# Kernel tuning notes

Hardware: AMD Instinct MI355X
Metric: run time of the kernel (lower is better)

Reference implementation:

```python
import jax, jax.numpy as jnp
from jax import lax
import numpy as np

D_MODEL = 1024
BATCH = 8
SEQ = 2048
DEPTH = 2

GRID_W = 64
CTX_LEN = 256
N_EVEN = (DEPTH + 1) // 2
N_ODD = DEPTH // 2

MLA_HEADS = 8
MLA_Q_RANK = 384
MLA_KV_RANK = 256
MLA_NOPE = 64
MLA_ROPE = 32
MLA_V = 64
MLA_QK = MLA_NOPE + MLA_ROPE
GQA_HEADS = 8
GQA_KV_HEADS = 2
GQA_DIM = 64
EVEN_SPLITS = (MLA_Q_RANK, MLA_KV_RANK, MLA_ROPE, GQA_HEADS * GQA_DIM,
               GQA_KV_HEADS * GQA_DIM, GQA_KV_HEADS * GQA_DIM)
EVEN_IN = sum(EVEN_SPLITS)
EVEN_MIX = MLA_HEADS * MLA_V + GQA_HEADS * GQA_DIM
MLSTM_HEADS = 8
MLSTM_QK = 64
MLSTM_V = 128
MLSTM_CONV = 3
MLSTM_CHUNK = 64
ODD_SPLITS = (2 * MLSTM_HEADS * MLSTM_QK, MLSTM_HEADS * MLSTM_V, MLSTM_HEADS * MLSTM_V, 4 * MLSTM_HEADS)
ODD_IN = sum(ODD_SPLITS)
D_FF = 2816
FFN_CONV = 3

Q_BLOCK = 128
ROPE_THETA = 10000.0
EPS = 1e-6


def rmsnorm(x, g):
    xf = x.astype(jnp.float32)
    y = xf * lax.rsqrt(jnp.mean(xf * xf, axis=-1, keepdims=True) + EPS)
    return (y * g.astype(jnp.float32)).astype(x.dtype)


def modulate(h, shift, scale):
    return h * (1 + scale) + shift


def split_cols(p, sizes):
    return jnp.split(p, np.cumsum(sizes)[:-1].tolist(), axis=-1)


def dwconv(x, w, b):
    width, T = w.shape[0], x.shape[1]
    left = (width - 1) // 2
    xp = jnp.pad(x, ((0, 0), (left, width - 1 - left), (0, 0)))
    return sum(xp[:, j:j + T] * w[j] for j in range(width)) + b


def axial_rope_tables(n_tokens, rot_dim):
    rows = n_tokens // GRID_W
    row = jnp.repeat(jnp.arange(rows), GRID_W).astype(jnp.float32)
    col = jnp.tile(jnp.arange(GRID_W), rows).astype(jnp.float32)
    n_freq = rot_dim // 4
    inv = ROPE_THETA ** (-jnp.arange(n_freq, dtype=jnp.float32) / n_freq)
    a_r, a_c = row[:, None] * inv, col[:, None] * inv
    ang = jnp.concatenate([a_r, a_r, a_c, a_c], axis=-1)
    return jnp.cos(ang), jnp.sin(ang)


def apply_rope(x, cos, sin):
    a1, a2, b1, b2 = jnp.split(x, 4, axis=-1)
    rot = jnp.concatenate([-a2, a1, -b2, b1], axis=-1)
    shape = (1, x.shape[1]) + (1,) * (x.ndim - 3) + (x.shape[-1],)
    return x * cos.reshape(shape).astype(x.dtype) + rot * sin.reshape(shape).astype(x.dtype)


def attend(q, k, v):
    B, T, G, R, dk = q.shape
    nb = T // Q_BLOCK
    scale = dk ** -0.5
    qb = jnp.moveaxis(q.reshape(B, nb, Q_BLOCK, G, R, dk), 1, 0)

    def block(qi):
        s = jnp.einsum('bqgrd,bsgd->bgrqs', qi, k).astype(jnp.float32) * scale
        p = jax.nn.softmax(s, axis=-1).astype(v.dtype)
        return jnp.einsum('bgrqs,bsgd->bqgrd', p, v)

    out = lax.map(block, qb)
    return jnp.moveaxis(out, 0, 1).reshape(B, T, G, R, v.shape[-1])


def mla_q(cq, g_qa, w_qb, g_q, rope):
    B, T, _ = cq.shape
    q = jnp.dot(rmsnorm(cq, g_qa), w_qb).reshape(B, T, MLA_HEADS, MLA_QK)
    q = rmsnorm(q, g_q)
    if rope is not None:
        q = jnp.concatenate([q[..., :MLA_NOPE], apply_rope(q[..., MLA_NOPE:], *rope)], axis=-1)
    return q[:, :, :, None, :]


def mla_kv(ckv, k_rope, g_kva, w_kvb, g_k, rope):
    B, T, _ = ckv.shape
    kv = jnp.dot(rmsnorm(ckv, g_kva), w_kvb).reshape(B, T, MLA_HEADS, MLA_NOPE + MLA_V)
    k_nope, v = kv[..., :MLA_NOPE], kv[..., MLA_NOPE:]
    k_pe = jnp.broadcast_to(k_rope[:, :, None, :], (B, T, MLA_HEADS, MLA_ROPE))
    k = rmsnorm(jnp.concatenate([k_nope, k_pe], axis=-1), g_k)
    if rope is not None:
        k = jnp.concatenate([k[..., :MLA_NOPE], apply_rope(k[..., MLA_NOPE:], *rope)], axis=-1)
    return k, v


def gqa_q(q, g_q, rope):
    B, T, _ = q.shape
    q = rmsnorm(q.reshape(B, T, GQA_HEADS, GQA_DIM), g_q)
    if rope is not None:
        q = apply_rope(q, *rope)
    return q.reshape(B, T, GQA_KV_HEADS, GQA_HEADS // GQA_KV_HEADS, GQA_DIM)


def gqa_kv(k, v, g_k, rope):
    B, T, _ = k.shape
    k = rmsnorm(k.reshape(B, T, GQA_KV_HEADS, GQA_DIM), g_k)
    if rope is not None:
        k = apply_rope(k, *rope)
    return k, v.reshape(B, T, GQA_KV_HEADS, GQA_DIM)


def even_mixer(h_lat, h_ctx, w_in, g_qa, w_qb, g_kva, w_kvb, g_mq, g_mk, g_gq, g_gk, w_out,
               rope_mla, rope_gqa, need_ctx_out):
    cq_l, ckv_l, kr_l, gq_l, gk_l, gv_l = split_cols(jnp.dot(h_lat, w_in), EVEN_SPLITS)
    cq_c, ckv_c, kr_c, gq_c, gk_c, gv_c = split_cols(jnp.dot(h_ctx, w_in), EVEN_SPLITS)
    ka_c, va_c = mla_kv(ckv_c, kr_c, g_kva, w_kvb, g_mk, None)
    ka_l, va_l = mla_kv(ckv_l, kr_l, g_kva, w_kvb, g_mk, rope_mla)
    kb_c, vb_c = gqa_kv(gk_c, gv_c, g_gk, None)
    kb_l, vb_l = gqa_kv(gk_l, gv_l, g_gk, rope_gqa)
    ka, va = jnp.concatenate([ka_c, ka_l], axis=1), jnp.concatenate([va_c, va_l], axis=1)
    kb, vb = jnp.concatenate([kb_c, kb_l], axis=1), jnp.concatenate([vb_c, vb_l], axis=1)

    def merge(o_a, o_b):
        B, T = o_a.shape[:2]
        return jnp.dot(jnp.concatenate([o_a.reshape(B, T, -1), o_b.reshape(B, T, -1)], axis=-1), w_out)

    out_lat = merge(attend(mla_q(cq_l, g_qa, w_qb, g_mq, rope_mla), ka, va),
                    attend(gqa_q(gq_l, g_gq, rope_gqa), kb, vb))
    out_ctx = None
    if need_ctx_out:
        out_ctx = merge(attend(mla_q(cq_c, g_qa, w_qb, g_mq, None), ka_c, va_c),
                        attend(gqa_q(gq_c, g_gq, None), kb_c, vb_c))
    return out_lat, out_ctx


def mlstm_inputs(h, w_in, conv_w, conv_b, gate_b):
    B, T, _ = h.shape
    qk, v, o, g = split_cols(jnp.dot(h, w_in), ODD_SPLITS)
    q, k = jnp.split(jax.nn.silu(dwconv(qk, conv_w, conv_b)), 2, axis=-1)

    def heads(t, d):
        return jnp.swapaxes(t.reshape(B, T, MLSTM_HEADS, d), 1, 2).astype(jnp.float32)

    g = (g + gate_b).astype(jnp.float32).reshape(B, T, 4, MLSTM_HEADS)
    g = jnp.transpose(g, (2, 0, 3, 1))
    gates = (g[0], jax.nn.log_sigmoid(g[1]), g[2], jax.nn.log_sigmoid(g[3]))
    return heads(q, MLSTM_QK), heads(k, MLSTM_QK) * MLSTM_QK ** -0.5, heads(v, MLSTM_V), o, gates


def mlstm_state_update(state, k, v, log_i, b):
    C, n, m = state
    b_last = b[..., -1]
    a = b_last[..., None] - b + log_i
    m_new = jnp.maximum(b_last + m, jnp.max(a, axis=-1))
    decay = jnp.exp(b_last + m - m_new)
    w = jnp.exp(a - m_new[..., None])
    C_new = decay[..., None, None] * C + jnp.einsum('bhs,bhsv,bhsd->bhvd', w, v, k)
    n_new = decay[..., None] * n + jnp.einsum('bhs,bhsd->bhd', w, k)
    return (C_new, n_new, m_new)


def mlstm_chunkwise(q, k, v, log_i, log_f, state0):
    B, H, T, dk = q.shape
    dv = v.shape[-1]
    L = MLSTM_CHUNK
    nc = T // L
    lower = jnp.tril(jnp.ones((L, L), dtype=bool))

    def chunks(t):
        return jnp.moveaxis(t.reshape((B, H, nc, L) + t.shape[3:]), 2, 0)

    def step(state, inp):
        C, n, m = state
        qc, kc, vc, ic, fc = inp
        b = jnp.cumsum(fc, axis=-1)
        logw = jnp.where(lower, b[..., :, None] - b[..., None, :] + ic[..., None, :], -jnp.inf)
        log_inter = b + m[..., None]
        m_t = jnp.maximum(log_inter, jnp.max(logw, axis=-1))
        w_inter = jnp.exp(log_inter - m_t)
        s = jnp.einsum('bhtd,bhsd->bhts', qc, kc) * jnp.exp(logw - m_t[..., None])
        num = w_inter[..., None] * jnp.einsum('bhvd,bhtd->bhtv', C, qc) + jnp.einsum('bhts,bhsv->bhtv', s, vc)
        den = w_inter * jnp.einsum('bhd,bhtd->bht', n, qc) + jnp.sum(s, axis=-1)
        h = num / jnp.maximum(jnp.abs(den), jnp.exp(-m_t))[..., None]
        return mlstm_state_update(state, kc, vc, ic, b), h

    state, h = lax.scan(step, state0, (chunks(q), chunks(k), chunks(v), chunks(log_i), chunks(log_f)))
    return jnp.moveaxis(h, 0, 2).reshape(B, H, T, dv), state


def mlstm_direction(q_l, k_l, v_l, li_l, lf_l, q_c, k_c, v_c, li_c, lf_c, need_ctx_out):
    B, H = q_l.shape[:2]
    state0 = (jnp.zeros((B, H, MLSTM_V, MLSTM_QK), jnp.float32),
              jnp.zeros((B, H, MLSTM_QK), jnp.float32),
              jnp.zeros((B, H), jnp.float32))
    if need_ctx_out:
        h_c, state_c = mlstm_chunkwise(q_c, k_c, v_c, li_c, lf_c, state0)
    else:
        h_c = None
        state_c = mlstm_state_update(state0, k_c, v_c, li_c, jnp.cumsum(lf_c, axis=-1))
    h_l, _ = mlstm_chunkwise(q_l, k_l, v_l, li_l, lf_l, state_c)
    return h_l, h_c


def odd_mixer(h_lat, h_ctx, w_in, conv_w, conv_b, gate_b, out_g, w_out, need_ctx_out):
    q_l, k_l, v_l, o_l, g_l = mlstm_inputs(h_lat, w_in, conv_w, conv_b, gate_b)
    q_c, k_c, v_c, o_c, g_c = mlstm_inputs(h_ctx, w_in, conv_w, conv_b, gate_b)

    def rev(t):
        return jnp.flip(t, axis=2)

    hf_l, hf_c = mlstm_direction(q_l, k_l, v_l, g_l[0], g_l[1], q_c, k_c, v_c, g_c[0], g_c[1], need_ctx_out)
    hb_l, hb_c = mlstm_direction(rev(q_l), rev(k_l), rev(v_l), rev(g_l[2]), rev(g_l[3]),
                                 rev(q_c), rev(k_c), rev(v_c), rev(g_c[2]), rev(g_c[3]), need_ctx_out)

    def readout(hf, hb, o):
        h = jnp.swapaxes(hf + rev(hb), 1, 2)
        B, T = h.shape[:2]
        h = rmsnorm(h, out_g).reshape(B, T, -1).astype(o.dtype)
        return jnp.dot(h * jax.nn.sigmoid(o), w_out)

    out_lat = readout(hf_l, hb_l, o_l)
    out_ctx = readout(hf_c, hb_c, o_c) if need_ctx_out else None
    return out_lat, out_ctx


def conv_ffn(h, w_up, conv_w, conv_b, w_down):
    gate, val = jnp.split(jnp.dot(h, w_up), 2, axis=-1)
    return jnp.dot(jax.nn.silu(dwconv(gate, conv_w, conv_b)) * val, w_down)


def setup_inputs(seed: int = 0) -> dict:
    key = jax.random.key(seed)
    keys = jax.random.split(key, 40)
    counter = iter(range(40))
    D = D_MODEL

    def nrm(shape, scale):
        return jax.random.normal(keys[next(counter)], shape, jnp.float32) * scale

    def gain(shape):
        return 1.0 + nrm(shape, 0.05)
# ... rest of the reference not shown
```

## Files before the change

kernel.hip:

```cpp
#include <hip/hip_runtime.h>
#include <hip/hip_cooperative_groups.h>
#include <cstdio>
namespace cg = cooperative_groups;

typedef unsigned short bf16_t;
using bf16x8 = __attribute__((ext_vector_type(8))) short;
using f32x16 = __attribute__((ext_vector_type(16))) float;
using f32x4 = __attribute__((ext_vector_type(4))) float;
#define DI __device__ __forceinline__
#define MFMA(a, b, c) __builtin_amdgcn_mfma_f32_32x32x16_bf16((a), (b), (c), 0, 0, 0)
#define MFMA16(a, b, c) __builtin_amdgcn_mfma_f32_16x16x32_bf16((a), (b), (c), 0, 0, 0)
#define LDS_BARRIER() do { asm volatile("s_waitcnt lgkmcnt(0)" ::: "memory"); __builtin_amdgcn_s_barrier(); asm volatile("" ::: "memory"); } while (0)
#define TID ((int)(threadIdx.x & 255))
#define HBI ((int)(threadIdx.x >> 8))

constexpr float EPSF = 1e-6f;
constexpr float LOG2E = 1.4426950408889634f;
constexpr int NTHREADS = 512;
constexpr int HB_SMEM = 73728;
constexpr int SMEM_ALL = 2 * HB_SMEM;
constexpr int GP = 72;
constexpr int CP = 132;
constexpr int ROWSS_OFF = 67584;

// ... 64 lines not shown
DI uint4 pack8(const float* v) { uint4 o; o.x = pack2(v[0], v[1]); o.y = pack2(v[2], v[3]); o.z = pack2(v[4], v[5]); o.w = pack2(v[6], v[7]); return o; }
DI void unpack8(uint4 u, float* v) { v[0] = bflo(u.x); v[1] = bfhi(u.x); v[2] = bflo(u.y); v[3] = bfhi(u.y); v[4] = bflo(u.z); v[5] = bfhi(u.z); v[6] = bflo(u.w); v[7] = bfhi(u.w); }
DI int crow(int reg, int h) { return (reg & 3) + 8 * (reg >> 2) + 4 * h; }
DI float sigmoidf_(float x) { return __builtin_amdgcn_rcpf(1.f + __expf(-x)); }
DI float siluf_(float x) { return x * __builtin_amdgcn_rcpf(1.f + __expf(-x)); }
DI float logsigmoidf_(float x) { return fminf(x, 0.f) - log1pf(__expf(-fabsf(x))); }
DI f32x16 zero16() { f32x16 z;
#pragma unroll
    for (int i = 0; i < 16; ++i) z[i] = 0.f; return z; }

DI void row_info(int m0, int& b, int& t0, bool& lat) {
    if (m0 < 16384) { b = m0 >> 11; t0 = m0 & 2047; lat = true; }
    else { int q = m0 - 16384; b = q >> 8; t0 = q & 255; lat = false; }
}

template <bool SS, bool HALO, class Epi>
DI void gemm_tile(const bf16_t* ap0, const bf16_t* ap1, const bf16_t* ap2, const bf16_t* ap3, unsigned mk0, unsigned mk1, unsigned mk2, unsigned mk3, const bf16_t* __restrict__ Bt, int ldb, int K, char* smem, Epi epi) {
    const int tid = TID, lane = tid & 63, w = tid >> 6, h = lane >> 5, r = lane & 31;
    const int wm = w >> 1, wn = w & 1;
    const int lr = tid >> 3, kc = tid & 7;
    ap0 += kc * 8; ap1 += kc * 8; ap2 += kc * 8; ap3 += kc * 8;
    const bf16_t* bp0 = Bt + (size_t)lr * ldb + kc * 8;
    const bf16_t* bp1 = bp0 + (size_t)32 * ldb; const bf16_t* bp2 = bp0 + (size_t)64 * ldb; const bf16_t* bp3 = bp0 + (size_t)96 * ldb;
    f32x16 acc00 = zero16(), acc01 = zero16(), acc10 = zero16(), acc11 = zero16();
    float ss0 = 0.f, ss1 = 0.f, ss2 = 0.f, ss3 = 0.f;
    uint4 ra0, ra1, ra2, ra3, rb0, rb1, rb2, rb3;
    const int nk = K >> 6;
#define GLOAD(k0) { ra0 = *(const uint4*)(ap0 + (k0)); ra1 = *(const uint4*)(ap1 + (k0)); ra2 = *(const uint4*)(ap2 + (k0)); ra3 = *(const uint4*)(ap3 + (k0)); \
                    rb0 = *(const uint4*)(bp0 + (k0)); rb1 = *(const uint4*)(bp1 + (k0)); rb2 = *(const uint4*)(bp2 + (k0)); rb3 = *(const uint4*)(bp3 + (k0)); }
#define SSQ(ssv, rv) { if (SS) { float f_[8]; unpack8(rv, f_); ssv += f_[0]*f_[0] + f_[1]*f_[1] + f_[2]*f_[2] + f_[3]*f_[3] + f_[4]*f_[4] + f_[5]*f_[5] + f_[6]*f_[6] + f_[7]*f_[7]; } }
#define MSK(rv, mk) { rv.x &= mk; rv.y &= mk; rv.z &= mk; rv.w &= mk; }
#define SWRITE(s_) { if (HALO) { MSK(ra0, mk0) MSK(ra1, mk1) MSK(ra2, mk2) MSK(ra3, mk3) } bf16_t* As_ = (bf16_t*)(smem + (s_) * 36864) + lr * GP + kc * 8; bf16_t* Bs_ = As_ + 128 * GP; \
                     *(uint4*)(As_) = ra0; *(uint4*)(As_ + 32 * GP) = ra1; *(uint4*)(As_ + 64 * GP) = ra2; *(uint4*)(As_ + 96 * GP) = ra3; \
                     *(uint4*)(Bs_) = rb0; *(uint4*)(Bs_ + 32 * GP) = rb1; *(uint4*)(Bs_ + 64 * GP) = rb2; *(uint4*)(Bs_ + 96 * GP) = rb3; \
                     SSQ(ss0, ra0) SSQ(ss1, ra1) SSQ(ss2, ra2) SSQ(ss3, ra3) }
    GLOAD(0) SWRITE(0) __syncthreads();
#pragma unroll 1
    for (int kt = 0; kt < nk; ++kt) {
        if (kt + 1 < nk) GLOAD((kt + 1) * 64)
        {
            const bf16_t* As = (const bf16_t*)(smem + (kt & 1) * 36864) + (wm * 64 + r) * GP + h * 8;
            const bf16_t* Bs = (const bf16_t*)(smem + (kt & 1) * 36864) + 128 * GP + (wn * 64 + r) * GP + h * 8;
#pragma unroll
            for (int ks = 0; ks < 4; ++ks) {
                const bf16x8 a0 = *(const bf16x8*)(As + ks * 16), a1 = *(const bf16x8*)(As + 32 * GP + ks * 16);
                const bf16x8 b0 = *(const bf16x8*)(Bs + ks * 16), b1 = *(const bf16x8*)(Bs + 32 * GP + ks * 16);
                acc00 = MFMA(a0, b0, acc00); acc01 = MFMA(a0, b1, acc01); acc10 = MFMA(a1, b0, acc10); acc11 = MFMA(a1, b1, acc11);
            }
        }
        if (kt + 1 < nk) SWRITE((kt + 1) & 1)
        __syncthreads();
    }
#undef GLOAD
#undef SWRITE
#undef SSQ
#undef MSK
    float* Cs = (float*)smem;
    {
        float* cb = Cs + (wm * 64 + 4 * h) * CP + wn * 64 + r;
#pragma unroll
        for (int g = 0; g < 16; ++g) {
            const int ro = (g & 3) + 8 * (g >> 2);
            cb[ro * CP] = acc00[g]; cb[ro * CP + 32] = acc01[g]; cb[(ro + 32) * CP] = acc10[g]; cb[(ro + 32) * CP + 32] = acc11[g];
        }
    }
    if (SS) {
        float* rowss = (float*)(smem + ROWSS_OFF);
        ss0 += __shfl_xor(ss0, 1); ss0 += __shfl_xor(ss0, 2); ss0 += __shfl_xor(ss0, 4);
        ss1 += __shfl_xor(ss1, 1); ss1 += __shfl_xor(ss1, 2); ss1 += __shfl_xor(ss1, 4);
        ss2 += __shfl_xor(ss2, 1); ss2 += __shfl_xor(ss2, 2); ss2 += __shfl_xor(ss2, 4);
        ss3 += __shfl_xor(ss3, 1); ss3 += __shfl_xor(ss3, 2); ss3 += __shfl_xor(ss3, 4);
        if (kc == 0) { rowss[lr] = ss0; rowss[lr + 32] = ss1; rowss[lr + 64] = ss2; rowss[lr + 96] = ss3; }
    }
    __syncthreads();
    epi((const float*)smem, (const float*)(smem + ROWSS_OFF));
    __syncthreads();
}


DI int g_row(int i) { return ((i * 8 + (int)(threadIdx.x >> 6)) * 8) + (int)((threadIdx.x & 63) >> 3); }
DI int b_perm(int row) { return ((row >> 5) & 1) * 128 + (row >> 6) * 32 + (row & 31); }
DI int g_chunk(int row) { return (int)(threadIdx.x & 7) ^ ((row >> 1) & 7); }
#define GLDS(g_, l_) __builtin_amdgcn_global_load_lds((const unsigned*)(g_), (unsigned*)(l_), 16, 0, 0)
template <class Epi>
DI void gemm256(const char* wsb, const bf16_t* a0p, const bf16_t* a1p, const bf16_t* a2p, const bf16_t* a3p,
                const bf16_t* b0p, const bf16_t* b1p, const bf16_t* b2p, const bf16_t* b3p, int K, char* smem_all, Epi epi) {
    const unsigned a0 = (unsigned)((const char*)a0p - wsb), a1 = (unsigned)((const char*)a1p - wsb), a2 = (unsigned)((const char*)a2p - wsb), a3 = (unsigned)((const char*)a3p - wsb);
    const unsigned b0 = (unsigned)((const char*)b0p - wsb), b1 = (unsigned)((const char*)b1p - wsb), b2 = (unsigned)((const char*)b2p - wsb), b3 = (unsigned)((const char*)b3p - wsb);
    const int lane = threadIdx.x & 63, wid = __builtin_amdgcn_readfirstlane(threadIdx.x >> 6), wr = wid >> 2, wc = wid & 3, fr = lane & 15, fq = lane >> 4;
    f32x4 acc[8][4];
#pragma unroll
    for (int m = 0; m < 8; ++m)
#pragma unroll
        for (int n = 0; n < 4; ++n) acc[m][n] = (f32x4){0.f, 0.f, 0.f, 0.f};
#define STAGE256(buf, k0) { char* sa_ = smem_all + (buf) * 65536 + wid * 1024; char* sb_ = sa_ + 32768; const char* wk_ = wsb + (size_t)(k0) * 2; \
        GLDS(wk_ + a0, sa_); GLDS(wk_ + a1, sa_ + 8192); GLDS(wk_ + a2, sa_ + 16384); GLDS(wk_ + a3, sa_ + 24576); \
        GLDS(wk_ + b0, sb_); GLDS(wk_ + b1, sb_ + 8192); GLDS(wk_ + b2, sb_ + 16384); GLDS(wk_ + b3, sb_ + 24576); }
    const int sw = (fr >> 1) & 7;
    const unsigned offA = (wr * 128 + fr) * 128, offB = 32768 + (wc * 64 + fr) * 128;
    const unsigned co0 = ((0 + fq) ^ sw) << 4, co1 = ((4 + fq) ^ sw) << 4;
    const unsigned lds0 = (unsigned)(size_t)smem_all;
    const int nt = K >> 6;
    STAGE256(0, 0)
    asm volatile("s_waitcnt vmcnt(0)" ::: "memory");
    __syncthreads();
#pragma unroll 1
    for (int t = 0; t < nt; ++t) {
        const int cur = t & 1;
        if (t + 1 < nt) STAGE256(cur ^ 1, (t + 1) * 64)
        const unsigned lb = lds0 + cur * 65536;
        const unsigned aA0 = lb + offA + co0, aA1 = lb + offA + co1, aB0 = lb + offB + co0, aB1 = lb + offB + co1;
        bf16x8 Bq0[4], Bq1[4], Aq0[2], Aq1[2];
#define DSR(dst, addr, off) asm volatile("ds_read_b128 %0, %1 offset:%2" : "=v"(dst) : "v"(addr), "n"(off) : "memory")
#define LDA2(dst, addr, mo) { DSR(dst[0], addr, (mo) * 2048); DSR(dst[1], addr, ((mo) + 1) * 2048); }
#define LDB4(dst, addr) { DSR(dst[0], addr, 0); DSR(dst[1], addr, 2048); DSR(dst[2], addr, 4096); DSR(dst[3], addr, 6144); }
#define WAIT_A(n, X) asm volatile("s_waitcnt lgkmcnt(" #n ")" : "+v"(X[0]), "+v"(X[1]) :: "memory")
#define WAIT_AB(n, X, Y) asm volatile("s_waitcnt lgkmcnt(" #n ")" : "+v"(X[0]), "+v"(X[1]), "+v"(Y[0]), "+v"(Y[1]), "+v"(Y[2]), "+v"(Y[3]) :: "memory")
#define MM8(Aq, Bq, mo) { _Pragma("unroll") for (int m = 0; m < 2; ++m) _Pragma("unroll") for (int n = 0; n < 4; ++n) acc[(mo) + m][n] = MFMA16(Bq[n], Aq[m], acc[(mo) + m][n]); }
        LDB4(Bq0, aB0) LDA2(Aq0, aA0, 0) LDA2(Aq1, aA0, 2)
        WAIT_AB(2, Aq0, Bq0);
        MM8(Aq0, Bq0, 0)
        LDA2(Aq0, aA0, 4)
        WAIT_A(2, Aq1);
        MM8(Aq1, Bq0, 2)
        LDA2(Aq1, aA0, 6) LDB4(Bq1, aB1)
        WAIT_A(6, Aq0);
        MM8(Aq0, Bq0, 4)
        LDA2(Aq0, aA1, 0)
        WAIT_A(6, Aq1);
        MM8(Aq1, Bq0, 6)
        LDA2(Aq1, aA1, 2)
        WAIT_AB(2, Aq0, Bq1);
        MM8(Aq0, Bq1, 0)
        LDA2(Aq0, aA1, 4)
        WAIT_A(2, Aq1);
        MM8(Aq1, Bq1, 2)
        LDA2(Aq1, aA1, 6)
        WAIT_A(2, Aq0);
        MM8(Aq0, Bq1, 4)
        WAIT_A(0, Aq1);
        MM8(Aq1, Bq1, 6)
#undef DSR
#undef LDA2
#undef LDB4
#undef WAIT_A
#undef WAIT_AB
#undef MM8
        asm volatile("s_waitcnt vmcnt(0)" ::: "memory");
        __syncthreads();
    }
#undef STAGE256
    int t_ = threadIdx.x;
    asm volatile("" : "+v"(t_));
    const int lane_ = t_ & 63, wid_ = t_ >> 6, wr_ = wid_ >> 2, wc_ = wid_ & 3, fr_ = lane_ & 15, fq_ = lane_ >> 4, hb_ = t_ >> 8;
#pragma unroll
    for (int p = 0; p < 2; ++p) {
        {
            float* Cs = (float*)(smem_all + wr_ * HB_SMEM) + fr_ * CP + wc_ * 32 + 4 * fq_;
#pragma unroll
            for (int m = 0; m < 8; ++m)
#pragma unroll
                for (int n = 0; n < 2; ++n) *(f32x4*)(Cs + (m * 16) * CP + n * 16) = acc[m][2 * p + n];
        }
        __syncthreads();
        epi((const float*)(smem_all + hb_ * HB_SMEM), hb_, p, t_ & 255);
        __syncthreads();
    }
}

DI void epi_store_bf16(const float* Cs, bf16_t* dst, int ld, int tid) {
#pragma unroll 2
    for (int j = 0; j < 8; ++j) {
        int c = tid + 256 * j, row = c >> 4, cc = c & 15;
        const float4* cp = (const float4*)(Cs + row * CP + cc * 8);
        float4 f0 = cp[0], f1 = cp[1];
        float v[8] = {f0.x, f0.y, f0.z, f0.w, f1.x, f1.y, f1.z, f1.w};
        *(uint4*)(dst + (size_t)row * ld + cc * 8) = pack8(v);
    }
}
DI void epi_resid(const float* Cs, const float* src, float* dst, const float* gate, int tid) {
#pragma unroll 4
    for (int j = 0; j < 16; ++j) {
        int c = tid + 256 * j, row = c >> 5, c4 = c & 31;
        float4 cv = *(const float4*)(Cs + row * CP + c4 * 4);
        float4 sv = *(const float4*)(src + (size_t)row * 1024 + c4 * 4);
        float4 gv = *(const float4*)(gate + c4 * 4);
        float4 o; o.x = sv.x + gv.x * cv.x; o.y = sv.y + gv.y * cv.y; o.z = sv.z + gv.z * cv.z; o.w = sv.w + gv.w * cv.w;
        *(float4*)(dst + (size_t)row * 1024 + c4 * 4) = o;
    }
}

DI int wsrc_col(int mode, int tn, int c) {
    if (mode == 0) return tn * 128 + c;
    if (mode == 1) {
        const int np = tn * 128;
        if (np < 512) return 672 + np + c;
        if (np < 640) return 1184 + np - 512 + c;
        if (np < 768) return 1312 + np - 640 + c;
        if (np < 1152) return np - 768 + c;
        if (np < 1408) return 384 + np - 1152 + c;
        return c < 32 ? 640 + c : -1;
    }
    if (mode == 2) return c < 96 ? tn * 96 + c : -1;
    return c < 64 ? 64 * tn + c : 2816 + 64 * tn + c - 64;
}
DI void wtile(const float* __restrict__ src, int Nsrc, const float* __restrict__ g, bf16_t* __restrict__ dst, int K, int k0, int tn, int mode, char* smem) {
    bf16_t* T = (bf16_t*)smem;
    const int tid = TID, lane = tid & 63, w = tid >> 6, rsub = lane >> 5, c4 = (lane & 31) * 4;
    int sc = wsrc_col(mode, tn, c4);
    if (sc >= Nsrc) sc = -1;
#pragma unroll 8
    for (int i = 0; i < 16; ++i) {
        const int rr = w * 32 + 2 * i + rsub;
        float4 v = make_float4(0.f, 0.f, 0.f, 0.f);
        if (sc >= 0) { v = *(const float4*)(src + (size_t)(k0 + rr) * Nsrc + sc); if (g) { const float gg = g[k0 + rr]; v.x *= gg; v.y *= gg; v.z *= gg; v.w *= gg; } }
        T[(c4 + 0) * 130 + rr] = f2bf(v.x);
        T[(c4 + 1) * 130 + rr] = f2bf(v.y);
        T[(c4 + 2) * 130 + rr] = f2bf(v.z);
        T[(c4 + 3) * 130 + rr] = f2bf(v.w);
    }
    __syncthreads();
#pragma unroll
    for (int j = 0; j < 8; ++j) {
        const int c = tid + 256 * j, n = c >> 4, kc = c & 15;
        const unsigned* s32 = (const unsigned*)(T + n * 130 + kc * 8);
        uint4 o; o.x = s32[0]; o.y = s32[1]; o.z = s32[2]; o.w = s32[3];
        *(uint4*)(dst + (size_t)(tn * 128 + n) * K + k0 + kc * 8) = o;
    }
    __syncthreads();
}

DI void mod_item(const Params& p, int item, char* smem) {
    const int tid = TID, lane = tid & 63, w = tid >> 6, hl = lane >> 5, cl = lane & 31;
    const int l = item / 192, n0 = (item % 192) * 32;
    float* sl = (float*)smem;
    for (int i = tid; i < 9216; i += 256) {
        int rr = i >> 10, k = i & 1023;
        float cv = rr < 8 ? p.c[rr * 1024 + k] : p.c_ctx[k];
        sl[i] = cv / (1.f + expf(-cv));
// ... 493 lines not shown
            const int nt = 2 * nt2 + sj, m0 = (2 * mt2 + si) * 128;
            const float* src; float* dst; int mb;
            if (m0 < 16384) { src = srcLat + (size_t)m0 * 1024; dst = dstLat + (size_t)m0 * 1024; mb = m0 >> 11; }
            else { src = srcCtx + (size_t)(m0 - 16384) * 1024; dst = dstCtx + (size_t)(m0 - 16384) * 1024; mb = 8; }
            epi_resid(Cs, src + nt * 128, dst + nt * 128, mod + (size_t)mb * 6144 + gate_idx * 1024 + nt * 128, tid);
        };
        const int r0 = g_row(0), r1 = g_row(1), r2 = g_row(2), r3 = g_row(3);
        const bf16_t* Ab = A + (size_t)mt2 * 256 * K;
        const bf16_t* Bb = W + (size_t)nt2 * 256 * K;
        gemm256(p.ws, Ab + (size_t)r0 * K + g_chunk(r0) * 8, Ab + (size_t)r1 * K + g_chunk(r1) * 8, Ab + (size_t)r2 * K + g_chunk(r2) * 8, Ab + (size_t)r3 * K + g_chunk(r3) * 8,
                Bb + (size_t)b_perm(r0) * K + g_chunk(r0) * 8, Bb + (size_t)b_perm(r1) * K + g_chunk(r1) * 8, Bb + (size_t)b_perm(r2) * K + g_chunk(r2) * 8, Bb + (size_t)b_perm(r3) * K + g_chunk(r3) * 8,
                K, smem_all, epi);
    }
    if (ctx_small) {
        char* smem = smem_all + HBI * HB_SMEM;
        for (int id0 = blockIdx.x * 2; id0 < 128; id0 += gridDim.x * 2) {
            const int id = id0 + HBI, nt = id >> 4, m0 = 16384 + (id & 15) * 128;
            auto epi = [&](const float* Cs, const float*) {
                epi_resid(Cs, srcCtx + (size_t)(m0 - 16384) * 1024 + nt * 128, dstCtx + (size_t)(m0 - 16384) * 1024 + nt * 128, mod + (size_t)8 * 6144 + gate_idx * 1024 + nt * 128, TID);
            };
            const bf16_t* Ar = A + (size_t)(m0 + (TID >> 3)) * K;
            gemm_tile<false, false>(Ar, Ar + (size_t)32 * K, Ar + (size_t)64 * K, Ar + (size_t)96 * K, 0u, 0u, 0u, 0u, W + (size_t)nt * 128 * K, K, K, smem, epi);
        }
    }
}

DI float4 conv4(float4 w0, float4 w1, float4 w2, float4 bb, float4 gm, float4 g0, float4 gp, float4 v) {
    float4 o;
    o.x = siluf_(w0.x * gm.x + w1.x * g0.x + w2.x * gp.x + bb.x) * v.x;
    o.y = siluf_(w0.y * gm.y + w1.y * g0.y + w2.y * gp.y + bb.y) * v.y;
    o.z = siluf_(w0.z * gm.z + w1.z * g0.z + w2.z * gp.z + bb.z) * v.z;
    o.w = siluf_(w0.w * gm.w + w1.w * g0.w + w2.w * gp.w + bb.w) * v.w;
    return o;
}
DI void halo_info(int mt, int& base, int& T, int& tstart) {
    int ti;
    if (mt < 136) { base = (mt / 17) * 2048; T = 2048; ti = mt % 17; }
    else { int q = mt - 136; base = 16384 + (q / 3) * 256; T = 256; ti = q % 3; }
    tstart = 126 * ti - 1;
}
DI const bf16_t* halo_ptr(const bf16_t* H, const bf16_t* Z, int mt2, int row) {
    int base, T, tstart; halo_info(2 * mt2 + (row >> 7), base, T, tstart);
    const int t = tstart + (row & 127);
    return (t >= 0 && t < T) ? H + (size_t)(base + t) * 1024 + g_chunk(row) * 8 : Z;
}
DI void phase_ffn_up(const Params& p, const bf16_t* W, const float* convw, const float* convb, int mtiles2, char* smem_all) {
    const bf16_t* H = (const bf16_t*)(p.ws + OFF_H);
    const bf16_t* Z = (const bf16_t*)(p.ws + OFF_ZROW);
    bf16_t* ACT = (bf16_t*)(p.ws + OFF_ACT);
    for (int id = blockIdx.x; id < mtiles2 * 22; id += gridDim.x) {
        const int nt2 = id / mtiles2, mt2 = id % mtiles2;
        auto epi = [&](const float* Cs, int si, int sj, int tid) {
            const int nt = 2 * nt2 + sj;
            int base, T, tstart; halo_info(2 * mt2 + si, base, T, tstart);
            const int cc = tid & 7;
            const int cg0 = nt * 64 + cc * 8;
            const float4 w0a = *(const float4*)(convw + cg0), w0b = *(const float4*)(convw + cg0 + 4);
            const float4 w1a = *(const float4*)(convw + 2816 + cg0), w1b = *(const float4*)(convw + 2816 + cg0 + 4);
            const float4 w2a = *(const float4*)(convw + 5632 + cg0), w2b = *(const float4*)(convw + 5632 + cg0 + 4);
            const float4 bba = *(const float4*)(convb + cg0), bbb = *(const float4*)(convb + cg0 + 4);
#pragma unroll
            for (int j = 0; j < 4; ++j) {
                const int rr = (tid >> 3) + 32 * j, t = tstart + rr;
                if (rr >= 1 && rr <= 126 && t < T) {
                    const float4* a = (const float4*)(Cs + (rr - 1) * CP + cc * 8);
                    const float4* bq = (const float4*)(Cs + rr * CP + cc * 8);
                    const float4* c = (const float4*)(Cs + (rr + 1) * CP + cc * 8);
                    const float4* d = (const float4*)(Cs + rr * CP + 64 + cc * 8);
                    const float4 oa = conv4(w0a, w1a, w2a, bba, a[0], bq[0], c[0], d[0]);
                    const float4 ob = conv4(w0b, w1b, w2b, bbb, a[1], bq[1], c[1], d[1]);
                    uint4 u; u.x = pack2(oa.x, oa.y); u.y = pack2(oa.z, oa.w); u.z = pack2(ob.x, ob.y); u.w = pack2(ob.z, ob.w);
                    *(uint4*)(ACT + (size_t)(base + t) * 2816 + cg0) = u;
                }
            }
        };
        const int r0 = g_row(0), r1 = g_row(1), r2 = g_row(2), r3 = g_row(3);
        const bf16_t* Bb = W + (size_t)nt2 * 256 * 1024;
        gemm256(p.ws, halo_ptr(H, Z, mt2, r0), halo_ptr(H, Z, mt2, r1), halo_ptr(H, Z, mt2, r2), halo_ptr(H, Z, mt2, r3),
                Bb + (size_t)b_perm(r0) * 1024 + g_chunk(r0) * 8, Bb + (size_t)b_perm(r1) * 1024 + g_chunk(r1) * 8, Bb + (size_t)b_perm(r2) * 1024 + g_chunk(r2) * 8, Bb + (size_t)b_perm(r3) * 1024 + g_chunk(r3) * 8,
                1024, smem_all, epi);
    }
}

DI void phase_inproj1(const Params& p, char* smem_all) {
    const bf16_t* H = (const bf16_t*)(p.ws + OFF_H);
    const bf16_t* W = (const bf16_t*)(p.ws + OFF_WT_IN1);
    for (int id = blockIdx.x; id < 72 * 13; id += gridDim.x) {
        const int nt2 = id / 72, mt2 = id % 72;
        if (mt2 >= 64 && nt2 >= 8 && nt2 < 12) continue;
        auto epi = [&](const float* Cs, int si, int sj, int tid) {
            const int nt = 2 * nt2 + sj, m0 = (2 * mt2 + si) * 128;
            if (nt < 8) epi_store_bf16(Cs, (bf16_t*)(p.ws + OFF_QKRAW) + (size_t)m0 * 1024 + nt * 128, 1024, tid);
            else if (nt < 16) epi_store_bf16(Cs, (bf16_t*)(p.ws + OFF_V1) + (size_t)m0 * 1024 + (nt - 8) * 128, 1024, tid);
            else if (nt < 24) epi_store_bf16(Cs, (bf16_t*)(p.ws + OFF_OG) + (size_t)m0 * 1024 + (nt - 16) * 128, 1024, tid);
            else if (nt == 24) {
                const int row = tid >> 1, half = tid & 1;
                float* dst = (float*)(p.ws + OFF_GATES) + (size_t)(m0 + row) * 32 + half * 16;
#pragma unroll
                for (int i = 0; i < 16; ++i) {
                    int c = half * 16 + i;
                    float v = Cs[row * CP + c] + p.ml_gate_b[c];
                    if (c & 8) v = logsigmoidf_(v);
                    dst[i] = v;
                }
            }
        };
        const int r0 = g_row(0), r1 = g_row(1), r2 = g_row(2), r3 = g_row(3);
        const bf16_t* Ab = H + (size_t)mt2 * 256 * 1024;
        const bf16_t* Bb = W + (size_t)nt2 * 256 * 1024;
        gemm256(p.ws, Ab + (size_t)r0 * 1024 + g_chunk(r0) * 8, Ab + (size_t)r1 * 1024 + g_chunk(r1) * 8, Ab + (size_t)r2 * 1024 + g_chunk(r2) * 8, Ab + (size_t)r3 * 1024 + g_chunk(r3) * 8,
                Bb + (size_t)b_perm(r0) * 1024 + g_chunk(r0) * 8, Bb + (size_t)b_perm(r1) * 1024 + g_chunk(r1) * 8, Bb + (size_t)b_perm(r2) * 1024 + g_chunk(r2) * 8, Bb + (size_t)b_perm(r3) * 1024 + g_chunk(r3) * 8,
                1024, smem_all, epi);
    }
}

DI void phase_qkconv(const Params& p) {
    const bf16_t* QK = (const bf16_t*)(p.ws + OFF_QKRAW);
    bf16_t* QC = (bf16_t*)(p.ws + OFF_H);
    {
        const int lane = threadIdx.x & 63, gw = blockIdx.x * 8 + (threadIdx.x >> 6);
        const float* GT = (const float*)(p.ws + OFF_GATES);
        float* SC = (float*)(p.ws + OFF_SCAN);
        for (int seg = gw; seg < 2304; seg += gridDim.x * 8) {
            const int step = seg % 18, dir = (seg / 18) & 1, hd = (seg / 36) & 7, b = seg / 288;
            int base, P0;
            if (step < 2) { base = 16384 + b * 256; P0 = (dir ? 1 - step : step) * 128; } else { base = b * 2048; P0 = (dir ? 17 - step : step - 2) * 128; }
            const int pa = dir ? P0 + 127 - lane : P0 + lane, pb = dir ? pa - 64 : pa + 64;
            const float* ga = GT + (size_t)(base + pa) * 32 + dir * 16 + hd; const float* gb = GT + (size_t)(base + pb) * 32 + dir * 16 + hd;
            const float i0 = ga[0], f0 = ga[8], i1 = gb[0], f1 = gb[8];
            float b0 = f0, b1 = f1;
#pragma unroll
            for (int off = 1; off < 64; off <<= 1) { float t0 = __shfl_up(b0, off), t1 = __shfl_up(b1, off); if (lane >= off) { b0 += t0; b1 += t1; } }
            b1 += __shfl(b0, 63);
            float p0 = i0 - b0, p1 = i1 - b1;
            const float c0 = p0, c1 = p1;
#pragma unroll
            for (int off = 1; off < 64; off <<= 1) { float t0 = __shfl_up(p0, off), t1 = __shfl_up(p1, off); if (lane >= off) { p0 = fmaxf(p0, t0); p1 = fmaxf(p1, t1); } }
            p1 = fmaxf(p1, __shfl(p0, 63));
            float* o = SC + (size_t)seg * 384;
            o[lane] = b0; o[64 + lane] = b1; o[128 + lane] = p0; o[192 + lane] = p1; o[256 + lane] = c0; o[320 + lane] = c1;
        }
    }
    for (int c = blockIdx.x * NTHREADS + threadIdx.x; c < 18432 * 128; c += gridDim.x * NTHREADS) {
        const int row = c >> 7, col = (c & 127) * 8;
        int T, t;
        if (row < 16384) { T = 2048; t = row & 2047; } else { T = 256; t = (row - 16384) & 255; }
        float acc[8];
        { const float4 b0 = *(const float4*)(p.ml_conv_b + col), b1 = *(const float4*)(p.ml_conv_b + col + 4);
          acc[0] = b0.x; acc[1] = b0.y; acc[2] = b0.z; acc[3] = b0.w; acc[4] = b1.x; acc[5] = b1.y; acc[6] = b1.z; acc[7] = b1.w; }
#pragma unroll
        for (int dj = 0; dj < 3; ++dj) {
            const int tt = t + dj - 1;
            const float on = (tt >= 0 && tt < T) ? 1.f : 0.f;
            const int rr = row + min(max(tt, 0), T - 1) - t;
            float f[8]; unpack8(*(const uint4*)(QK + (size_t)rr * 1024 + col), f);
            const float4 w0 = *(const float4*)(p.ml_conv_w + dj * 1024 + col), w1 = *(const float4*)(p.ml_conv_w + dj * 1024 + col + 4);
            acc[0] += w0.x * on * f[0]; acc[1] += w0.y * on * f[1]; acc[2] += w0.z * on * f[2]; acc[3] += w0.w * on * f[3];
            acc[4] += w1.x * on * f[4]; acc[5] += w1.y * on * f[5]; acc[6] += w1.z * on * f[6]; acc[7] += w1.w * on * f[7];
        }
        const float sc = col >= 512 ? 0.125f : 1.f;
#pragma unroll
        for (int i = 0; i < 8; ++i) acc[i] = siluf_(acc[i]) * sc;
        *(uint4*)(QC + (size_t)row * 1024 + col) = pack8(acc);
    }
}

DI void phase_mlstm(const Params& p, char* smem) {
    constexpr int LP = 72, TP = 136, L = 128;
    bf16_t* Qc = (bf16_t*)smem;
    bf16_t* Kc = Qc + L * LP;
    bf16_t* KcT = Kc + L * LP;
    bf16_t* VcT = KcT + 64 * TP;
    bf16_t* VwT = VcT + 64 * TP;
    bf16_t* Pm = VwT + 64 * TP;
    bf16_t* Cb = Pm + L * TP;
    float* fa = (float*)(Cb + 64 * LP);
    float* bcum = fa; float* ig = fa + 128; float* mtv = fa + 256; float* wint = fa + 384; float* denI = fa + 512; float* denX = fa + 640;
    float* wgt = fa + 768; float* nvec = fa + 896; float* scal = fa + 960; float* csv = fa + 1024; float* denP = fa + 1152;
    static_assert((2 * L * LP + 3 * 64 * TP + L * TP + 64 * LP) * 2 + 1408 * 4 <= SMEM_ALL, "mLSTM LDS");
    const int lane0 = threadIdx.x & 63, w = __builtin_amdgcn_readfirstlane(threadIdx.x >> 6);
    const bf16_t* QK = (const bf16_t*)(p.ws + OFF_H);
    const bf16_t* V1 = (const bf16_t*)(p.ws + OFF_V1);
    const float* GT = (const float*)(p.ws + OFF_GATES);
    for (int item = blockIdx.x; item < 256; item += gridDim.x) {
        const int vh = item & 1, dir = (item >> 1) & 1, hd = (item >> 2) & 7, b = item >> 5;
        bf16_t* Hout = (bf16_t*)(p.ws + (dir ? OFF_HB : OFF_HF));
        f32x16 accC = zero16();
        float m_prev = 0.f;
        for (int i = w * 64 + lane0; i < 64 * LP; i += 512) Cb[i] = 0;
        if (w == 0) nvec[lane0] = 0.f;
        int lane = lane0, tid = w * 64 + lane0, h = lane0 >> 5, r = lane0 & 31;
        int u = tid >> 2, part = tid & 3;
        uint4 rq0, rq1, rk0, rk1, rv0, rv1;
        float sc_b = 0.f, sc_p = 0.f, sc_c = 0.f, sc_bl = 0.f, sc_pl = 0.f;
#define ML_STEP_GEOM(st, base_, P0_) { if ((st) < 2) { base_ = 16384 + b * 256; P0_ = (dir ? 1 - (st) : (st)) * L; } else { base_ = b * 2048; P0_ = (dir ? 17 - (st) : (st) - 2) * L; } }
#define ML_PREFETCH(st) { int base_, P0_; ML_STEP_GEOM(st, base_, P0_) \
// ... 331 lines not shown
```

Before: 1.812 ms.

## Rebalance mLSTM input-projection tiles with half-width tail tiles and skip padded gate columns

```diff
diff --git a/kernel.hip b/kernel.hip
--- a/kernel.hip
+++ b/kernel.hip
@@ -170,7 +170,7 @@
 DI int b_perm(int row) { return ((row >> 5) & 1) * 128 + (row >> 6) * 32 + (row & 31); }
 DI int g_chunk(int row) { return (int)(threadIdx.x & 7) ^ ((row >> 1) & 7); }
 #define GLDS(g_, l_) __builtin_amdgcn_global_load_lds((const unsigned*)(g_), (unsigned*)(l_), 16, 0, 0)
-template <class Epi>
+template <int NH = -1, class Epi>
 DI void gemm256(const char* wsb, const bf16_t* a0p, const bf16_t* a1p, const bf16_t* a2p, const bf16_t* a3p,
                 const bf16_t* b0p, const bf16_t* b1p, const bf16_t* b2p, const bf16_t* b3p, int K, char* smem_all, Epi epi) {
     const unsigned a0 = (unsigned)((const char*)a0p - wsb), a1 = (unsigned)((const char*)a1p - wsb), a2 = (unsigned)((const char*)a2p - wsb), a3 = (unsigned)((const char*)a3p - wsb);
@@ -183,7 +183,7 @@
         for (int n = 0; n < 4; ++n) acc[m][n] = (f32x4){0.f, 0.f, 0.f, 0.f};
 #define STAGE256(buf, k0) { char* sa_ = smem_all + (buf) * 65536 + wid * 1024; char* sb_ = sa_ + 32768; const char* wk_ = wsb + (size_t)(k0) * 2; \
         GLDS(wk_ + a0, sa_); GLDS(wk_ + a1, sa_ + 8192); GLDS(wk_ + a2, sa_ + 16384); GLDS(wk_ + a3, sa_ + 24576); \
-        GLDS(wk_ + b0, sb_); GLDS(wk_ + b1, sb_ + 8192); GLDS(wk_ + b2, sb_ + 16384); GLDS(wk_ + b3, sb_ + 24576); }
+        if (NH < 0 || (wid >> 2) == NH) { GLDS(wk_ + b0, sb_); GLDS(wk_ + b1, sb_ + 8192); GLDS(wk_ + b2, sb_ + 16384); GLDS(wk_ + b3, sb_ + 24576); } }
     const int sw = (fr >> 1) & 7;
     const unsigned offA = (wr * 128 + fr) * 128, offB = 32768 + (wc * 64 + fr) * 128;
     const unsigned co0 = ((0 + fq) ^ sw) << 4, co1 = ((4 + fq) ^ sw) << 4;
@@ -204,7 +204,7 @@
 #define LDB4(dst, addr) { DSR(dst[0], addr, 0); DSR(dst[1], addr, 2048); DSR(dst[2], addr, 4096); DSR(dst[3], addr, 6144); }
 #define WAIT_A(n, X) asm volatile("s_waitcnt lgkmcnt(" #n ")" : "+v"(X[0]), "+v"(X[1]) :: "memory")
 #define WAIT_AB(n, X, Y) asm volatile("s_waitcnt lgkmcnt(" #n ")" : "+v"(X[0]), "+v"(X[1]), "+v"(Y[0]), "+v"(Y[1]), "+v"(Y[2]), "+v"(Y[3]) :: "memory")
-#define MM8(Aq, Bq, mo) { _Pragma("unroll") for (int m = 0; m < 2; ++m) _Pragma("unroll") for (int n = 0; n < 4; ++n) acc[(mo) + m][n] = MFMA16(Bq[n], Aq[m], acc[(mo) + m][n]); }
+#define MM8(Aq, Bq, mo) { _Pragma("unroll") for (int m = 0; m < 2; ++m) _Pragma("unroll") for (int n = 0; n < 4; ++n) if (NH < 0 || (n >> 1) == NH) acc[(mo) + m][n] = MFMA16(Bq[n], Aq[m], acc[(mo) + m][n]); }
         LDB4(Bq0, aB0) LDA2(Aq0, aA0, 0) LDA2(Aq1, aA0, 2)
         WAIT_AB(2, Aq0, Bq0);
         MM8(Aq0, Bq0, 0)
@@ -243,6 +243,7 @@
     const int lane_ = t_ & 63, wid_ = t_ >> 6, wr_ = wid_ >> 2, wc_ = wid_ & 3, fr_ = lane_ & 15, fq_ = lane_ >> 4, hb_ = t_ >> 8;
 #pragma unroll
     for (int p = 0; p < 2; ++p) {
+        if (NH >= 0 && p != NH) continue;
         {
             float* Cs = (float*)(smem_all + wr_ * HB_SMEM) + fr_ * CP + wc_ * 32 + 4 * fq_;
 #pragma unroll
@@ -902,36 +903,47 @@
     }
 }
 
+DI void inproj1_epi(const Params& p, const float* Cs, int nt, int m0, int tid) {
+    if (nt < 8) epi_store_bf16(Cs, (bf16_t*)(p.ws + OFF_QKRAW) + (size_t)m0 * 1024 + nt * 128, 1024, tid);
+    else if (nt < 16) epi_store_bf16(Cs, (bf16_t*)(p.ws + OFF_V1) + (size_t)m0 * 1024 + (nt - 8) * 128, 1024, tid);
+    else if (nt < 24) epi_store_bf16(Cs, (bf16_t*)(p.ws + OFF_OG) + (size_t)m0 * 1024 + (nt - 16) * 128, 1024, tid);
+    else if (nt == 24) {
+        const int row = tid >> 1, half = tid & 1;
+        float* dst = (float*)(p.ws + OFF_GATES) + (size_t)(m0 + row) * 32 + half * 16;
+#pragma unroll 4
+        for (int i = 0; i < 16; ++i) {
+            int c = half * 16 + i;
+            float v = Cs[row * CP + c] + p.ml_gate_b[c];
+            if (c & 8) v = logsigmoidf_(v);
+            dst[i] = v;
+        }
+    }
+}
+DI void inproj1_tile_of(int f, int& nt2, int& mt2) { if (f < 576) { nt2 = f / 72; mt2 = f % 72; } else { const int g = f - 576; nt2 = 8 + g / 64; mt2 = g % 64; } }
 DI void phase_inproj1(const Params& p, char* smem_all) {
     const bf16_t* H = (const bf16_t*)(p.ws + OFF_H);
     const bf16_t* W = (const bf16_t*)(p.ws + OFF_WT_IN1);
-    for (int id = blockIdx.x; id < 72 * 13; id += gridDim.x) {
-        const int nt2 = id / 72, mt2 = id % 72;
-        if (mt2 >= 64 && nt2 >= 8 && nt2 < 12) continue;
-        auto epi = [&](const float* Cs, int si, int sj, int tid) {
-            const int nt = 2 * nt2 + sj, m0 = (2 * mt2 + si) * 128;
-            if (nt < 8) epi_store_bf16(Cs, (bf16_t*)(p.ws + OFF_QKRAW) + (size_t)m0 * 1024 + nt * 128, 1024, tid);
-            else if (nt < 16) epi_store_bf16(Cs, (bf16_t*)(p.ws + OFF_V1) + (size_t)m0 * 1024 + (nt - 8) * 128, 1024, tid);
-            else if (nt < 24) epi_store_bf16(Cs, (bf16_t*)(p.ws + OFF_OG) + (size_t)m0 * 1024 + (nt - 16) * 128, 1024, tid);
-            else if (nt == 24) {
-                const int row = tid >> 1, half = tid & 1;
-                float* dst = (float*)(p.ws + OFF_GATES) + (size_t)(m0 + row) * 32 + half * 16;
-#pragma unroll
-                for (int i = 0; i < 16; ++i) {
-                    int c = half * 16 + i;
-                    float v = Cs[row * CP + c] + p.ml_gate_b[c];
-                    if (c & 8) v = logsigmoidf_(v);
-                    dst[i] = v;
-                }
-            }
-        };
-        const int r0 = g_row(0), r1 = g_row(1), r2 = g_row(2), r3 = g_row(3);
+    const int G = gridDim.x, nfr = 832 / G, rem = 832 - nfr * G, nhalf = 2 * rem + 72;
+    const int r0 = g_row(0), r1 = g_row(1), r2 = g_row(2), r3 = g_row(3);
+#define IN1_ARGS p.ws, Ab + (size_t)r0 * 1024 + g_chunk(r0) * 8, Ab + (size_t)r1 * 1024 + g_chunk(r1) * 8, Ab + (size_t)r2 * 1024 + g_chunk(r2) * 8, Ab + (size_t)r3 * 1024 + g_chunk(r3) * 8, \
+                Bb + (size_t)b_perm(r0) * 1024 + g_chunk(r0) * 8, Bb + (size_t)b_perm(r1) * 1024 + g_chunk(r1) * 8, Bb + (size_t)b_perm(r2) * 1024 + g_chunk(r2) * 8, Bb + (size_t)b_perm(r3) * 1024 + g_chunk(r3) * 8, \
+                1024, smem_all, epi
+    for (int trip = 0; trip < nfr; ++trip) {
+        int nt2, mt2; inproj1_tile_of(trip * G + blockIdx.x, nt2, mt2);
+        auto epi = [&](const float* Cs, int si, int sj, int tid) { inproj1_epi(p, Cs, 2 * nt2 + sj, (2 * mt2 + si) * 128, tid); };
         const bf16_t* Ab = H + (size_t)mt2 * 256 * 1024;
         const bf16_t* Bb = W + (size_t)nt2 * 256 * 1024;
-        gemm256(p.ws, Ab + (size_t)r0 * 1024 + g_chunk(r0) * 8, Ab + (size_t)r1 * 1024 + g_chunk(r1) * 8, Ab + (size_t)r2 * 1024 + g_chunk(r2) * 8, Ab + (size_t)r3 * 1024 + g_chunk(r3) * 8,
-                Bb + (size_t)b_perm(r0) * 1024 + g_chunk(r0) * 8, Bb + (size_t)b_perm(r1) * 1024 + g_chunk(r1) * 8, Bb + (size_t)b_perm(r2) * 1024 + g_chunk(r2) * 8, Bb + (size_t)b_perm(r3) * 1024 + g_chunk(r3) * 8,
-                1024, smem_all, epi);
-    }
+        gemm256<-1>(IN1_ARGS);
+    }
+    for (int hq = blockIdx.x; hq < nhalf; hq += G) {
+        int nt2, mt2, nh;
+        if (hq < 2 * rem) { inproj1_tile_of(nfr * G + (hq >> 1), nt2, mt2); nh = hq & 1; } else { nt2 = 12; mt2 = hq - 2 * rem; nh = 0; }
+        auto epi = [&](const float* Cs, int si, int, int tid) { inproj1_epi(p, Cs, 2 * nt2 + nh, (2 * mt2 + si) * 128, tid); };
+        const bf16_t* Ab = H + (size_t)mt2 * 256 * 1024;
+        const bf16_t* Bb = W + ((size_t)nt2 * 256 + nh * 128) * 1024;
+        gemm256<0>(IN1_ARGS);
+    }
+#undef IN1_ARGS
 }
 
 DI void phase_qkconv(const Params& p) {
```

Result: no change. 1.805 ms (-0.4%).
